# Kernel optimization log

Hardware: AMD Instinct MI355X
Metric: run time of the kernel (lower is better)

Reference implementation:

```python
"""Hybrid decoder block over all SEQ positions at once.

16 learned meta tokens (Hymba style) are prepended to the sequence. Each layer is one
pre-norm mixer sub-layer. A single combined input projection feeds two parallel causal
branches, each widened Mamba-style with a SiLU gate path:
  A) a multi-scale causal pooling mixer (PoolFormer style): trailing means over 2/4/8/16
     positions per channel group, minus the token, per-group linear map, per-channel scale;
  B) a chunked gated DeltaNet (Qwen3-Next style): short causal conv on q/k/v, L2-normalised
     q/k, per-head decay and beta, gated RMSNorm on the output.
Each branch is projected to D_MODEL, the branches are merged with per-channel sigmoid gates
(Griffin style), then one output projection and a residual add. A final RMSNorm follows and
the meta-token positions are dropped.

Inputs: x (BATCH, SEQ, D_MODEL) float32 plus learned parameters (stacked over DEPTH).
Output: (BATCH, SEQ, D_MODEL).
"""
import jax
import jax.numpy as jnp
from jax import lax
import numpy as np

D_MODEL = 2048
BATCH = 4
SEQ = 2048
DEPTH = 1

N_META = 16
POOL_GROUPS = 4
POOL_WINDOWS = (2, 4, 8, 16)
POOL_WIDTH = D_MODEL // 2
POOL_GROUP_DIM = POOL_WIDTH // POOL_GROUPS
DN_HEADS = 16
DN_HEAD_DIM = 128
DN_WIDTH = DN_HEADS * DN_HEAD_DIM
CONV_WIDTH = 4
CHUNK = 64
NORM_EPS = 1e-6
IN_SPLIT_SIZES = (POOL_WIDTH, POOL_WIDTH, DN_WIDTH, DN_WIDTH, DN_WIDTH, DN_WIDTH, DN_HEADS, DN_HEADS, D_MODEL, D_MODEL)
IN_COLS = 2 * POOL_WIDTH + 4 * DN_WIDTH + 2 * DN_HEADS + 2 * D_MODEL


def rmsnorm(x, w):
    xf = x.astype(jnp.float32)
    y = xf * lax.rsqrt(jnp.mean(xf * xf, axis=-1, keepdims=True) + NORM_EPS)
    return (y * w.astype(jnp.float32)).astype(x.dtype)


def l2norm(x):
    return x * lax.rsqrt(jnp.sum(x * x, axis=-1, keepdims=True) + NORM_EPS)


def causal_multiscale_pool(u, mix_w, scale):
    Bsz, L, _ = u.shape
    uf = u.astype(jnp.float32)
    csum = jnp.concatenate([jnp.zeros((Bsz, 1, POOL_WIDTH), jnp.float32), jnp.cumsum(uf, axis=1)], axis=1)
    t = jnp.arange(1, L + 1)
    pooled = []
    for gi, w in enumerate(POOL_WINDOWS):
        c = csum[..., gi * POOL_GROUP_DIM:(gi + 1) * POOL_GROUP_DIM]
        lag = jnp.pad(c, ((0, 0), (w, 0), (0, 0)))[:, :L + 1]
        cnt = jnp.minimum(t, w).astype(jnp.float32)[None, :, None]
        pooled.append((c[:, 1:] - lag[:, 1:]) / cnt)
    pooled = jnp.concatenate(pooled, axis=-1) - uf
    pooled = pooled.reshape(Bsz, L, POOL_GROUPS, POOL_GROUP_DIM)
    mixed = jnp.einsum('blgc,gcd->blgd', pooled, mix_w.astype(jnp.float32)).reshape(Bsz, L, POOL_WIDTH)
    return mixed * scale.astype(jnp.float32)


def causal_depthwise_conv_silu(x, w):
    K = w.shape[0]
    L = x.shape[1]
    xp = jnp.pad(x, ((0, 0), (K - 1, 0), (0, 0)))
    y = xp[:, K - 1:K - 1 + L] * w[K - 1]
    for kk in range(K - 1):
        y = y + xp[:, kk:kk + L] * w[kk]
    return jax.nn.silu(y)


def chunk_gated_delta_rule(q, k, v, beta, g):
    Bsz, Lp, H, Dk = q.shape
    Dv = v.shape[-1]
    N = Lp // CHUNK

    def to_chunks(t):
        return jnp.moveaxis(t.reshape((Bsz, N, CHUNK) + t.shape[2:]), 3, 1)

    q, k, v, beta, g = to_chunks(q), to_chunks(k), to_chunks(v), to_chunks(beta), to_chunks(g)
    gcum = jnp.cumsum(g, axis=-1)
    causal = jnp.tril(jnp.ones((CHUNK, CHUNK), bool))
    strict = jnp.tril(jnp.ones((CHUNK, CHUNK), bool), -1)
    diff = gcum[..., :, None] - gcum[..., None, :]
    decay = jnp.where(causal, jnp.exp(jnp.where(causal, diff, 0.0)), 0.0)
    k_beta = k * beta[..., None]
    v_beta = v * beta[..., None]
    lmat = jnp.where(strict, jnp.einsum('bhncd,bhnsd->bhncs', k_beta, k) * decay, 0.0)
    eye = jnp.eye(CHUNK, dtype=jnp.float32)
    tmat = lax.linalg.triangular_solve(eye + lmat, jnp.broadcast_to(eye, lmat.shape), left_side=True, lower=True)
    u_c = jnp.einsum('bhncs,bhnsd->bhncd', tmat, v_beta)
    w_c = jnp.einsum('bhncs,bhnsd->bhncd', tmat, k_beta * jnp.exp(gcum)[..., None])
    qk = jnp.where(causal, jnp.einsum('bhncd,bhnsd->bhncs', q, k) * decay, 0.0)
    q_dec = q * jnp.exp(gcum)[..., None]
    k_dec = k * jnp.exp(gcum[..., -1:] - gcum)[..., None]
    g_last = jnp.exp(gcum[..., -1])

    def step(S, xs):
        u_i, w_i, q_i, k_i, qk_i, gl_i = xs
        v_new = u_i - jnp.einsum('bhcd,bhde->bhce', w_i, S)
        o_i = jnp.einsum('bhcd,bhde->bhce', q_i, S) + jnp.einsum('bhcs,bhse->bhce', qk_i, v_new)
        S = S * gl_i[..., None, None] + jnp.einsum('bhcd,bhce->bhde', k_i, v_new)
        return S, o_i

    xs = tuple(jnp.moveaxis(t, 2, 0) for t in (u_c, w_c, q_dec, k_dec, qk, g_last))
    S0 = jnp.zeros((Bsz, H, Dk, Dv), jnp.float32)
    _, o = lax.scan(step, S0, xs)
    o = jnp.transpose(o, (1, 0, 3, 2, 4))
    return o.reshape(Bsz, Lp, H, Dv)


def gated_deltanet_branch(q, k, v, z, b, a, conv_w, A_log, dt_bias, norm_w):
    Bsz, L, _ = q.shape
    qkv = causal_depthwise_conv_silu(jnp.concatenate([q, k, v], axis=-1), conv_w)
    q, k, v = jnp.split(qkv.astype(jnp.float32), 3, axis=-1)
    heads = lambda t: t.reshape(Bsz, L, DN_HEADS, DN_HEAD_DIM)
    q = l2norm(heads(q)) * (DN_HEAD_DIM ** -0.5)
    k = l2norm(heads(k))
    v = heads(v)
    beta = jax.nn.sigmoid(b.astype(jnp.float32))
    g = -jnp.exp(A_log.astype(jnp.float32)) * jax.nn.softplus(a.astype(jnp.float32) + dt_bias.astype(jnp.float32))
    pad = (-N_META) % CHUNK
    front = lambda t: jnp.pad(t, ((0, 0), (pad, 0)) + ((0, 0),) * (t.ndim - 2))
    o = chunk_gated_delta_rule(front(q), front(k), front(v), front(beta), front(g))[:, pad:]
    o = rmsnorm(o, norm_w) * jax.nn.silu(heads(z.astype(jnp.float32)))
    return o.reshape(Bsz, L, DN_WIDTH)


def hybrid_layer(h, norm_w, w_in, conv_w, A_log, dt_bias, pool_mix, pool_scale, dn_norm_w, w_pool_out, w_dn_out, w_o):
    xn = rmsnorm(h, norm_w)
    proj = xn @ w_in
    splits = np.cumsum(IN_SPLIT_SIZES[:-1]).tolist()
    u_pool, z_pool, q, k, v, z_dn, b, a, gate_pool, gate_dn = jnp.split(proj, splits, axis=-1)
    y_pool = (causal_multiscale_pool(u_pool, pool_mix, pool_scale) * jax.nn.silu(z_pool.astype(jnp.float32))).astype(h.dtype)
    y_dn = gated_deltanet_branch(q, k, v, z_dn, b, a, conv_w, A_log, dt_bias, dn_norm_w).astype(h.dtype)
    merged = jax.nn.sigmoid(gate_pool) * (y_pool @ w_pool_out) + jax.nn.sigmoid(gate_dn) * (y_dn @ w_dn_out)
    return h + merged @ w_o


def setup_inputs(seed: int = 0) -> dict:
    key = jax.random.key(seed)
    ks = jax.random.split(key, 14)
    nrm = jax.random.normal
    x = nrm(ks[0], (BATCH, SEQ, D_MODEL), jnp.float32)
    meta_tokens = nrm(ks[1], (N_META, D_MODEL), jnp.float32)
    norm_w = 1.0 + 0.02 * nrm(ks[2], (DEPTH, D_MODEL), jnp.float32)
    w_in = nrm(ks[3], (DEPTH, D_MODEL, IN_COLS), jnp.float32) * D_MODEL ** -0.5
    conv_w = nrm(ks[4], (DEPTH, CONV_WIDTH, 3 * DN_WIDTH), jnp.float32) * CONV_WIDTH ** -0.5
    A_log = jnp.log(jax.random.uniform(ks[5], (DEPTH, DN_HEADS), jnp.float32, minval=1.0, maxval=16.0))
    dt = jnp.exp(jax.random.uniform(ks[6], (DEPTH, DN_HEADS), jnp.float32, minval=float(np.log(1e-3)), maxval=float(np.log(1e-1))))
    dt_bias = dt + jnp.log(-jnp.expm1(-dt))
    pool_mix = nrm(ks[7], (DEPTH, POOL_GROUPS, POOL_GROUP_DIM, POOL_GROUP_DIM), jnp.float32) * POOL_GROUP_DIM ** -0.5
    pool_scale = 1.0 + 0.02 * nrm(ks[8], (DEPTH, POOL_WIDTH), jnp.float32)
    dn_norm_w = 1.0 + 0.02 * nrm(ks[9], (DEPTH, DN_HEAD_DIM), jnp.float32)
    w_pool_out = nrm(ks[10], (DEPTH, POOL_WIDTH, D_MODEL), jnp.float32) * POOL_WIDTH ** -0.5
    w_dn_out = nrm(ks[11], (DEPTH, DN_WIDTH, D_MODEL), jnp.float32) * DN_WIDTH ** -0.5
    w_o = nrm(ks[12], (DEPTH, D_MODEL, D_MODEL), jnp.float32) * D_MODEL ** -0.5
    final_norm_w = 1.0 + 0.02 * nrm(ks[13], (D_MODEL,), jnp.float32)
    return {"x": x, "meta_tokens": meta_tokens, "norm_w": norm_w, "w_in": w_in, "conv_w": conv_w,
            "A_log": A_log, "dt_bias": dt_bias, "pool_mix": pool_mix, "pool_scale": pool_scale,
            "dn_norm_w": dn_norm_w, "w_pool_out": w_pool_out, "w_dn_out": w_dn_out, "w_o": w_o,
            "final_norm_w": final_norm_w}


def reference(x, meta_tokens, norm_w, w_in, conv_w, A_log, dt_bias, pool_mix, pool_scale, dn_norm_w, w_pool_out, w_dn_out, w_o, final_norm_w):
    Bsz = x.shape[0]
    meta = jnp.broadcast_to(meta_tokens.astype(x.dtype)[None], (Bsz, N_META, D_MODEL))
    h = jnp.concatenate([meta, x], axis=1)
    for i in range(DEPTH):
        h = hybrid_layer(h, norm_w[i], w_in[i], conv_w[i], A_log[i], dt_bias[i], pool_mix[i], pool_scale[i],
                         dn_norm_w[i], w_pool_out[i], w_dn_out[i], w_o[i])
    return rmsnorm(h[:, N_META:], final_norm_w)
```

## Files before the change

kernel.hip:

```cpp
#define MIX 0
#include <hip/hip_runtime.h>
#include <cstdint>
#include <cstdio>

typedef unsigned short bf16_t;
__device__ __forceinline__ float bf2f(bf16_t v) { return __uint_as_float(((unsigned)v) << 16); }
__device__ __forceinline__ bf16_t f2bf(float f) { unsigned u = __float_as_uint(f); return (bf16_t)((u + 0x7fffu + ((u >> 16) & 1u)) >> 16); }
__device__ __forceinline__ float sigmoidf_(float x) { return 1.f / (1.f + __expf(-x)); }
__device__ __forceinline__ float siluf_(float x) { return x / (1.f + __expf(-x)); }
__device__ __forceinline__ float softplusf_(float x) { return x > 20.f ? x : log1pf(__expf(x)); }

constexpr int DM = 2048, NB = 4, SEQ = 2048, NMETA = 16, LEXT = SEQ + NMETA;
constexpr int PW = 1024, PGD = 256, NH = 16, HD = 128, DNW = 2048, CHUNK = 64, NCH = 33, PADF = 48;
constexpr int INC = 14368;
constexpr int C_U = 0, C_ZP = 1024, C_Q = 2048, C_ZD = 8192, C_B = 10240, C_GP = 10272;
constexpr int MTOK = NB * SEQ;
constexpr int MROWS = MTOK + NMETA;
constexpr int MPAD = 8448;
constexpr int NPAD1 = 14592;
constexpr int YLD = 3072;
constexpr float EPS = 1e-6f;
constexpr int NUNITS = NB * NH * NCH;

constexpr size_t MiB = 1u << 20;
// ... 554 lines not shown
        int r = it;
        if (r < I_IN) { const int nblk = INC / 32, kb = r / nblk, nb = r % nblk, n0 = 32 * nb;
            const int dn0 = n0 < C_B ? n0 : (n0 < C_GP ? 14336 + (n0 - C_B) : n0 - 32);
            p0_transpose_item(a.in[3], INC, 64 * kb, n0, WinT, DM, dn0, 0, scr, F.lane); continue; } r -= I_IN;
        if (r < I_PO) { const int nblk = DM / 32, kb = r / nblk, nb = r % nblk; p0_transpose_item(a.in[10], DM, 64 * kb, 32 * nb, W2T, YLD, 32 * nb, 0, scr, F.lane); continue; } r -= I_PO;
        if (r < I_DN) { const int nblk = DM / 32, kb = r / nblk, nb = r % nblk; p0_transpose_item(a.in[11], DM, 64 * kb, 32 * nb, W2T, YLD, 32 * nb, 1024, scr, F.lane); continue; } r -= I_DN;
        if (r < I_WO) { const int nblk = DM / 32, kb = r / nblk, nb = r % nblk; p0_transpose_item(a.in[12], DM, 64 * kb, 32 * nb, WoT, DM, 32 * nb, 0, scr, F.lane); continue; } r -= I_WO;
        { const int g = r / 32, rr = r % 32, kb = rr / 8, nb = rr % 8;
          p0_transpose_item(a.in[7] + (size_t)g * PGD * PGD, PGD, 64 * kb, 32 * nb, MixT + (size_t)g * PGD * PGD, PGD, 32 * nb, 0, scr, F.lane); }
    }
    const float* nw = a.in[2];
    for (int r = gw; r < MPAD + (NPAD1 - INC); r += NGW) {
        if (r >= MROWS) { bf16_t* o = r < MPAD ? XN + (size_t)r * DM : WinT + (size_t)(INC + (r - MPAD)) * DM;
#pragma unroll
            for (int j = 0; j < 4; ++j) *(v4u*)(o + 8 * F.lane + 512 * j) = (v4u){0u, 0u, 0u, 0u};
            continue; }
        const float* src = r < MTOK ? a.in[0] + (size_t)r * DM : a.in[1] + (size_t)(r - MTOK) * DM;
        f32x4 v[8]; float s = 0.f;
#pragma unroll
        for (int j = 0; j < 8; ++j) { v[j] = *(const f32x4*)(src + 4 * F.lane + 256 * j); s += (v[j].x * v[j].x + v[j].y * v[j].y) + (v[j].z * v[j].z + v[j].w * v[j].w); }
        const float rs = rsqrtf(wave_sum(s) * (1.f / DM) + EPS);
        unsigned long long* o8 = (unsigned long long*)(XN + (size_t)r * DM) + F.lane;
#pragma unroll
        for (int j = 0; j < 8; ++j) { const f32x4 w = *(const f32x4*)(nw + 4 * F.lane + 256 * j);
            o8[64 * j] = (unsigned long long)pk2(v[j].x * rs * w.x, v[j].y * rs * w.y) | ((unsigned long long)pk2(v[j].z * rs * w.z, v[j].w * rs * w.w) << 32); }
    }
}

__device__ __forceinline__ void p2_pool(Frame& F, const Args& a) {
    const bf16_t* U = (const bf16_t*)(a.ws + WS_U); bf16_t* PO = (bf16_t*)(a.ws + WS_POOLED);
    const int gt = F.vcu * 512 + F.tid, NT = F.G * 512;
    for (int idx = gt; idx < MTOK * (PW / 8); idx += NT) {
        const int m = idx >> 7, c8 = (idx & 127) * 8, b = m >> 11, t = m & 2047, p = t + NMETA, win = 2 << (c8 >> 8);
        float s[8];
#pragma unroll
        for (int j = 0; j < 8; ++j) s[j] = 0.f;
        for (int w = 0; w < win; ++w) { const int pp = p - w;
            pg8::f32x4 x0, x1; pg8::unpack8(*(const pg8::u32x4*)(U + (size_t)ext_row(b, pp) * 1024 + c8), x0, x1);
#pragma unroll
            for (int j = 0; j < 4; ++j) { s[j] += x0[j]; s[4 + j] += x1[j]; } }
        pg8::f32x4 u0, u1; pg8::unpack8(*(const pg8::u32x4*)(U + (size_t)m * 1024 + c8), u0, u1);
        const float inv = 1.f / (float)win;
        pg8::f32x4 r0, r1;
#pragma unroll
        for (int j = 0; j < 4; ++j) { r0[j] = s[j] * inv - u0[j]; r1[j] = s[4 + j] * inv - u1[j]; }
        *(pg8::u32x4*)(PO + (size_t)m * 1024 + c8) = pg8::pack8(r0, r1);
    }
}
__device__ __forceinline__ void p2_chunk_prep_simple(Frame& F, const Args& a) {
    const bf16_t* QKV = (const bf16_t*)(a.ws + WS_QKV); const float* BA = (const float*)(a.ws + WS_BA);
    const float *conv_w = a.in[4], *A_log = a.in[5], *dt_bias = a.in[6];
    bf16_t *NW = (bf16_t*)(a.ws + WS_CH_NW), *UU = (bf16_t*)(a.ws + WS_CH_U), *QD = (bf16_t*)(a.ws + WS_CH_QD), *KDT = (bf16_t*)(a.ws + WS_CH_KDT), *QK = (bf16_t*)(a.ws + WS_CH_QK);
    float* GL = (float*)(a.ws + WS_CH_GL);
    LAS float* sm = (LAS float*)(F.lds + RING_OFF);
    LAS float *q = sm, *k = q + 8192, *v = k + 8192, *Am = v + 8192, *Tm = Am + 4096;
    LAS float *beta = (LAS float*)(F.lds + XTRA_OFF), *gc = beta + 64;
    const int tid = F.tid, lane = F.lane, wv = F.wave;
    for (int cu = F.vcu; cu < NUNITS; cu += F.G) {
        const int n = cu % NCH, bh = cu / NCH, h = bh % NH, b = bh / NH, p0 = CHUNK * n - PADF;
        for (int idx = tid; idx < 64 * 384; idx += 512) {
            const int i = idx / 384, c3 = idx % 384, which = c3 >> 7, d = c3 & 127, col = which * 2048 + h * HD + d, p = p0 + i;
            float val = 0.f;
            if (p >= 0) { float s = 0.f;
                for (int kk = 0; kk < 4; ++kk) { const int pp = p - 3 + kk; if (pp >= 0) s += conv_w[kk * 6144 + col] * bf2f(QKV[(size_t)ext_row(b, pp) * 6144 + col]); }
                val = siluf_(s); }
            (which == 0 ? q : which == 1 ? k : v)[i * 128 + d] = val;
        }
        if (tid < 64) { const int p = p0 + tid; float be = 0.f, g = 0.f;
            if (p >= 0) { const int r = ext_row(b, p); be = sigmoidf_(BA[(size_t)r * 32 + h]); g = -__expf(A_log[h]) * softplusf_(BA[(size_t)r * 32 + 16 + h] + dt_bias[h]); }
            beta[tid] = be; gc[tid] = g; }
        __syncthreads();
        if (tid == 0) { float s = 0.f; for (int i = 0; i < 64; ++i) { s += gc[i]; gc[i] = s; } }
        for (int r = wv; r < 128; r += 8) {
            LAS float* row = (r < 64 ? q + r * 128 : k + (r - 64) * 128);
            const float a0 = row[lane], a1 = row[lane + 64];
            const float rs = rsqrtf(wave_sum(a0 * a0 + a1 * a1) + EPS) * (r < 64 ? 0.08838834764831845f : 1.f);
            row[lane] = a0 * rs; row[lane + 64] = a1 * rs;
        }
        __syncthreads();
        bf16_t* oQK = QK + (size_t)cu * 4096;
        for (int idx = tid; idx < 4096; idx += 512) {
            const int i = idx >> 6, j = idx & 63; float akk = 0.f, aqk = 0.f;
            if (j <= i) { for (int d = 0; d < 128; ++d) { const float kj = k[j * 128 + d]; akk += k[i * 128 + d] * kj; aqk += q[i * 128 + d] * kj; }
                const float dec = __expf(gc[i] - gc[j]); akk *= beta[i] * dec; aqk *= dec; }
            Am[idx] = j < i ? akk : 0.f; oQK[idx] = f2bf(j <= i ? aqk : 0.f);
        }
        __syncthreads();
        if (tid < 64) { const int c = tid;
            for (int i = 0; i < 64; ++i) { float s = (i == c) ? 1.f : 0.f; for (int j = c; j < i; ++j) s -= Am[i * 64 + j] * Tm[j * 64 + c]; Tm[i * 64 + c] = (i >= c) ? s : 0.f; } }
        __syncthreads();
        bf16_t *oNW = NW + (size_t)cu * 8192, *oU = UU + (size_t)cu * 8192, *oQD = QD + (size_t)cu * 8192, *oKDT = KDT + (size_t)cu * 8192;
        const float gl = gc[63];
        for (int idx = tid; idx < 8192; idx += 512) {
            const int i = idx >> 7, d = idx & 127; float su = 0.f, sw = 0.f;
            for (int j = 0; j <= i; ++j) { const float t = Tm[i * 64 + j] * beta[j]; su += t * v[j * 128 + d]; sw += t * __expf(gc[j]) * k[j * 128 + d]; }
            oU[d * 64 + i] = f2bf(su); oNW[idx] = f2bf(-sw);
            oQD[idx] = f2bf(q[idx] * __expf(gc[i]));
            oKDT[d * 64 + i] = f2bf(k[idx] * __expf(gl - gc[i]));
        }
        if (tid == 0) GL[cu] = __expf(gl);
        __syncthreads();
    }
}

typedef short bf16x8_t __attribute__((ext_vector_type(8)));
typedef unsigned u32x2_t __attribute__((ext_vector_type(2)));
__device__ __forceinline__ u32x2_t pack4bf(f32x4 v) { u32x2_t r; r.x = pg8::cvt_pk_bf16(v[0], v[1]); r.y = pg8::cvt_pk_bf16(v[2], v[3]); return r; }

constexpr int QS_LD = 272, KT_LD = 144, AM_LD = 68;
constexpr int L_QS = 0, L_KS = 17408, L_KT = 34816, L_VT = 53248, L_AM = 71680, L_TM = 89088, L_TB = 106496, L_TW = 115712, L_XS = 124928;
static_assert(L_XS + 3 * 1152 <= RING_BYTES, "chunk-prep LDS map");
__device__ __forceinline__ void p2_chunk_prep_fast(Frame& F, const Args& a) {
    const bf16_t* QKV = (const bf16_t*)(a.ws + WS_QKV); const float* BA = (const float*)(a.ws + WS_BA);
    const float *conv_w = a.in[4], *A_log = a.in[5], *dt_bias = a.in[6];
    bf16_t *NW = (bf16_t*)(a.ws + WS_CH_NW), *UT = (bf16_t*)(a.ws + WS_CH_U), *QD = (bf16_t*)(a.ws + WS_CH_QD), *KDT = (bf16_t*)(a.ws + WS_CH_KDT), *QK = (bf16_t*)(a.ws + WS_CH_QK);
    float* GL = (float*)(a.ws + WS_CH_GL);
    LAS unsigned char* L = F.lds + RING_OFF;
    LAS float *Am = (LAS float*)(L + L_AM), *Tm = (LAS float*)(L + L_TM);
    LAS float *beta = (LAS float*)(F.lds + XTRA_OFF), *gc = beta + 64;
    const int tid = F.tid, lane = F.lane, w = F.wave, fr = lane & 15, fq = lane >> 4;
    for (int cu = F.vcu; cu < NUNITS; cu += F.G) {
        const int n = cu % NCH, bh = cu / NCH, h = bh % NH, b = bh / NH, p0 = CHUNK * n - PADF;
#pragma unroll 1
        for (int it = 0; it < 6; ++it) {
            const int item = tid + 512 * it, which = it >> 1, i = (item >> 4) & 63, d8 = (item & 15) * 8, col = which * 2048 + h * HD + d8, p = p0 + i;
            float v[8];
#pragma unroll
            for (int j = 0; j < 8; ++j) v[j] = 0.f;
            if (p >= 0) {
#pragma unroll
                for (int kk = 0; kk < 4; ++kk) { const int pp = p - 3 + kk;
                    if (pp >= 0) { pg8::f32x4 x0, x1; pg8::unpack8(*(const pg8::u32x4*)(QKV + (size_t)ext_row(b, pp) * 6144 + col), x0, x1);
                        const f32x4 w0 = *(const f32x4*)(conv_w + kk * 6144 + col), w1 = *(const f32x4*)(conv_w + kk * 6144 + col + 4);
#pragma unroll
                        for (int j = 0; j < 4; ++j) { v[j] += w0[j] * x0[j]; v[4 + j] += w1[j] * x1[j]; } } }
#pragma unroll
                for (int j = 0; j < 8; ++j) v[j] = siluf_(v[j]);
            }
            if (which < 2) { float ss = 0.f;
#pragma unroll
                for (int j = 0; j < 8; ++j) ss += v[j] * v[j];
                ss += __shfl_xor(ss, 1); ss += __shfl_xor(ss, 2); ss += __shfl_xor(ss, 4); ss += __shfl_xor(ss, 8);
                const float rs = rsqrtf(ss + EPS) * (which == 0 ? 0.08838834764831845f : 1.f);
#pragma unroll
                for (int j = 0; j < 8; ++j) v[j] *= rs; }
            const pg8::u32x4 pk = pg8::pack8((f32x4){v[0], v[1], v[2], v[3]}, (f32x4){v[4], v[5], v[6], v[7]});
            if (which < 2) *(LAS pg8::u32x4*)(L + (which == 0 ? L_QS : L_KS) + i * QS_LD + d8 * 2) = pk;
            if (which >= 1) { LAS unsigned char* T = L + (which == 1 ? L_KT : L_VT) + i * 2;
                const unsigned pw[4] = {pk.x, pk.y, pk.z, pk.w};
#pragma unroll
                for (int j = 0; j < 4; ++j) { *(LAS bf16_t*)(T + (d8 + 2 * j) * KT_LD) = (bf16_t)(pw[j] & 0xffffu); *(LAS bf16_t*)(T + (d8 + 2 * j + 1) * KT_LD) = (bf16_t)(pw[j] >> 16); } }
        }
        if (w == 7) {
            const int p = p0 + lane; float be = 0.f, g = 0.f;
            if (p >= 0) { const int r = ext_row(b, p); be = sigmoidf_(BA[(size_t)r * 32 + h]); g = -__expf(A_log[h]) * softplusf_(BA[(size_t)r * 32 + 16 + h] + dt_bias[h]); }
#pragma unroll
            for (int o = 1; o < 64; o <<= 1) { const float t = __shfl_up(g, o); if (lane >= o) g += t; }
            beta[lane] = be; gc[lane] = g;
        }
        __syncthreads();
        const float gl = gc[63];
        {
            const int kind = w >> 2, ti = w & 3;
            bf16x8_t af[4];
#pragma unroll
            for (int ks = 0; ks < 4; ++ks) af[ks] = *(const LAS bf16x8_t*)(L + L_KS + (16 * ti + fr) * QS_LD + (32 * ks + 8 * fq) * 2);
            bf16_t* oQK = QK + (size_t)cu * 4096;
#pragma unroll
            for (int tj = 0; tj < 4; ++tj) {
                if (kind == 0) {
                    if (tj > ti) continue;
                    f32x4 acc = (f32x4){0.f, 0.f, 0.f, 0.f};
#pragma unroll
                    for (int ks = 0; ks < 4; ++ks) acc = __builtin_amdgcn_mfma_f32_16x16x32_bf16(af[ks], *(const LAS bf16x8_t*)(L + L_KS + (16 * tj + fr) * QS_LD + (32 * ks + 8 * fq) * 2), acc, 0, 0, 0);
                    const int j = 16 * tj + fr; const float gj = gc[j];
#pragma unroll
                    for (int r = 0; r < 4; ++r) { const int i = 16 * ti + 4 * fq + r; Am[i * AM_LD + j] = j < i ? acc[r] * beta[i] * __expf(gc[i] - gj) : 0.f; }
                } else {
                    const int i = 16 * tj + fr; u32x2_t o = (u32x2_t){0u, 0u};
                    if (tj >= ti) {
                        f32x4 acc = (f32x4){0.f, 0.f, 0.f, 0.f};
#pragma unroll
                        for (int ks = 0; ks < 4; ++ks) acc = __builtin_amdgcn_mfma_f32_16x16x32_bf16(af[ks], *(const LAS bf16x8_t*)(L + L_QS + (16 * tj + fr) * QS_LD + (32 * ks + 8 * fq) * 2), acc, 0, 0, 0);
                        const float gi = gc[i];
#pragma unroll
                        for (int r = 0; r < 4; ++r) { const int j = 16 * ti + 4 * fq + r; acc[r] = j <= i ? acc[r] * __expf(gi - gc[j]) : 0.f; }
                        o = pack4bf(acc);
                    }
                    *(u32x2_t*)(oQK + i * 64 + 16 * ti + 4 * fq) = o;
                }
            }
        }
        __syncthreads();
        if (w == 0) {
            const int ab = fq, c = fr; float t[16];
#pragma unroll
            for (int r = 0; r < 16; ++r) { float s = (r == c) ? 1.f : 0.f;
#pragma unroll
                for (int m4 = 0; m4 < (r + 3) / 4; ++m4) { const f32x4 av = *(const LAS f32x4*)(Am + (16 * ab + r) * AM_LD + 16 * ab + 4 * m4);
#pragma unroll
                    for (int j = 0; j < 4; ++j) if (4 * m4 + j < r) s -= av[j] * t[4 * m4 + j]; }
                t[r] = s; Tm[(16 * ab + r) * AM_LD + 16 * ab + c] = s; }
        } else {
            bf16_t *oQD = QD + (size_t)cu * 8192, *oKDT = KDT + (size_t)cu * 8192;
            for (int idx = tid - 64; idx < 2048; idx += 448) {
                if (idx < 1024) { const int i = idx >> 4, d8 = (idx & 15) * 8; pg8::f32x4 x0, x1; pg8::unpack8(*(const LAS pg8::u32x4*)(L + L_QS + i * QS_LD + d8 * 2), x0, x1);
                    const float e = __expf(gc[i]); *(pg8::u32x4*)(oQD + i * 128 + d8) = pg8::pack8(x0 * e, x1 * e); }
                else { const int id = idx - 1024, d = id >> 3, i8 = (id & 7) * 8; pg8::f32x4 x0, x1; pg8::unpack8(*(const LAS pg8::u32x4*)(L + L_KT + d * KT_LD + i8 * 2), x0, x1);
#pragma unroll
                    for (int j = 0; j < 4; ++j) { x0[j] *= __expf(gl - gc[i8 + j]); x1[j] *= __expf(gl - gc[i8 + 4 + j]); }
                    *(pg8::u32x4*)(oKDT + d * 64 + i8) = pg8::pack8(x0, x1); }
            }
            if (tid == 64) GL[cu] = __expf(gl);
        }
        __syncthreads();
#pragma unroll
        for (int dd = 1; dd < 4; ++dd) {
            if (w < 4 - dd) {
                const int bb = w, ab = w + dd;
                f32x4 acc = (f32x4){0.f, 0.f, 0.f, 0.f};
                for (int c = bb; c < ab; ++c)
#pragma unroll
                    for (int ks = 0; ks < 4; ++ks) acc = __builtin_amdgcn_mfma_f32_16x16x4f32(Am[(16 * ab + fr) * AM_LD + 16 * c + 4 * ks + fq], Tm[(16 * c + 4 * ks + fq) * AM_LD + 16 * bb + fr], acc, 0, 0, 0);
                LAS float* Xs = (LAS float*)(L + L_XS + w * 1152);
#pragma unroll
                for (int r = 0; r < 4; ++r) Xs[(4 * fq + r) * 17 + fr] = acc[r];
                f32x4 acc2 = (f32x4){0.f, 0.f, 0.f, 0.f};
#pragma unroll
                for (int ks = 0; ks < 4; ++ks) acc2 = __builtin_amdgcn_mfma_f32_16x16x4f32(Tm[(16 * ab + fr) * AM_LD + 16 * ab + 4 * ks + fq], Xs[(4 * ks + fq) * 17 + fr], acc2, 0, 0, 0);
#pragma unroll
                for (int r = 0; r < 4; ++r) Tm[(16 * ab + 4 * fq + r) * AM_LD + 16 * bb + fr] = -acc2[r];
            }
            __syncthreads();
        }
        { const int i = tid >> 3, j8 = (tid & 7) * 8; f32x4 t0 = *(const LAS f32x4*)(Tm + i * AM_LD + j8), t1 = *(const LAS f32x4*)(Tm + i * AM_LD + j8 + 4); f32x4 b0, b1, w0, w1;
#pragma unroll
            for (int j = 0; j < 4; ++j) { const int ja = j8 + j, jb = j8 + 4 + j; const float ba = beta[ja], bb = beta[jb];
                b0[j] = ja <= i ? t0[j] * ba : 0.f; b1[j] = jb <= i ? t1[j] * bb : 0.f; w0[j] = b0[j] * __expf(gc[ja]); w1[j] = b1[j] * __expf(gc[jb]); }
            *(LAS pg8::u32x4*)(L + L_TB + i * KT_LD + j8 * 2) = pg8::pack8(b0, b1); *(LAS pg8::u32x4*)(L + L_TW + i * KT_LD + j8 * 2) = pg8::pack8(w0, w1); }
        __syncthreads();
        {
            bf16_t *oU = UT + (size_t)cu * 8192, *oNW = NW + (size_t)cu * 8192;
            bf16x8_t vf[2], kf[2];
#pragma unroll
            for (int ks = 0; ks < 2; ++ks) { vf[ks] = *(const LAS bf16x8_t*)(L + L_VT + (16 * w + fr) * KT_LD + (32 * ks + 8 * fq) * 2); kf[ks] = *(const LAS bf16x8_t*)(L + L_KT + (16 * w + fr) * KT_LD + (32 * ks + 8 * fq) * 2); }
#pragma unroll
            for (int mi = 0; mi < 4; ++mi) {
                f32x4 au = (f32x4){0.f, 0.f, 0.f, 0.f}, aw = (f32x4){0.f, 0.f, 0.f, 0.f};
#pragma unroll
                for (int ks = 0; ks < 2; ++ks) {
                    au = __builtin_amdgcn_mfma_f32_16x16x32_bf16(*(const LAS bf16x8_t*)(L + L_TB + (16 * mi + fr) * KT_LD + (32 * ks + 8 * fq) * 2), vf[ks], au, 0, 0, 0);
                    aw = __builtin_amdgcn_mfma_f32_16x16x32_bf16(kf[ks], *(const LAS bf16x8_t*)(L + L_TW + (16 * mi + fr) * KT_LD + (32 * ks + 8 * fq) * 2), aw, 0, 0, 0);
                }
                *(u32x2_t*)(oU + (16 * w + fr) * 64 + 16 * mi + 4 * fq) = pack4bf(au);
                *(u32x2_t*)(oNW + (16 * mi + fr) * 128 + 16 * w + 4 * fq) = pack4bf(-aw);
            }
        }
        __syncthreads();
    }
}

__device__ __forceinline__ void p3_scan_simple(Frame& F, const Args& a) {
    const bf16_t *NW = (const bf16_t*)(a.ws + WS_CH_NW), *UU = (const bf16_t*)(a.ws + WS_CH_U), *QD = (const bf16_t*)(a.ws + WS_CH_QD), *KDT = (const bf16_t*)(a.ws + WS_CH_KDT), *QK = (const bf16_t*)(a.ws + WS_CH_QK);
    const float* GL = (const float*)(a.ws + WS_CH_GL); bf16_t* O = (bf16_t*)(a.ws + WS_O);
    LAS float* sm = (LAS float*)(F.lds + RING_OFF);
    LAS float *nw = sm, *qd = sm + 8192, *kd = sm + 16384, *vn = sm + 24576;
    const int tid = F.tid, e = (tid >> 6) * 32 + (tid & 31), half = (tid >> 5) & 1, db = 64 * half; const bool act = tid < 256;
    for (int bh = F.vcu; bh < NB * NH; bh += F.G) {
        const int h = bh % NH, b = bh / NH;
        float S[64];
#pragma unroll
        for (int d = 0; d < 64; ++d) S[d] = 0.f;
        for (int n = 0; n < NCH; ++n) {
            const int cu = bh * NCH + n;
            for (int idx = tid; idx < 8192; idx += 512) { nw[idx] = bf2f(NW[(size_t)cu * 8192 + idx]); qd[idx] = bf2f(QD[(size_t)cu * 8192 + idx]);
                const int d = idx >> 6, i = idx & 63; kd[i * 128 + d] = bf2f(KDT[(size_t)cu * 8192 + idx]); }
            __syncthreads();
            const float gl = GL[cu];
            if (act) for (int i = 0; i < 64; ++i) { float s = 0.f;
#pragma unroll
                for (int d = 0; d < 64; ++d) s += nw[i * 128 + db + d] * S[d];
                s += __shfl_xor(s, 32); s += bf2f(UU[(size_t)cu * 8192 + e * 64 + i]);
                if (half == 0) vn[i * 128 + e] = s; }
            __syncthreads();
            if (act) {
                if (n > 0) for (int i = 0; i < 64; ++i) { float s = 0.f;
#pragma unroll
                    for (int d = 0; d < 64; ++d) s += qd[i * 128 + db + d] * S[d];
                    s += __shfl_xor(s, 32);
                    for (int j = 0; j <= i; ++j) s += bf2f(QK[(size_t)cu * 4096 + i * 64 + j]) * vn[j * 128 + e];
                    if (half == 0) O[(size_t)(b * SEQ + 64 * (n - 1) + i) * DNW + h * HD + e] = f2bf(s); }
#pragma unroll
                for (int d = 0; d < 64; ++d) S[d] *= gl;
                for (int i = 0; i < 64; ++i) { const float vi = vn[i * 128 + e];
#pragma unroll
                    for (int d = 0; d < 64; ++d) S[d] += kd[i * 128 + db + d] * vi; }
            }
            __syncthreads();
        }
    }
}


struct ScanOps { bf16x8_t nw[4], qd[4], qk[2], kd[2]; u32x2_t ut; float gl; };
constexpr int ST_LD = 272, VT_LD = 144;
__device__ __forceinline__ void p3_scan_fast(Frame& F, const Args& a) {
    const bf16_t *NW = (const bf16_t*)(a.ws + WS_CH_NW), *UT = (const bf16_t*)(a.ws + WS_CH_U), *QD = (const bf16_t*)(a.ws + WS_CH_QD), *KDT = (const bf16_t*)(a.ws + WS_CH_KDT), *QK = (const bf16_t*)(a.ws + WS_CH_QK);
    const float* GL = (const float*)(a.ws + WS_CH_GL); bf16_t* O = (bf16_t*)(a.ws + WS_O); float* GL2 = (float*)(a.ws + WS_CTL) + 1024;
    LAS unsigned char* ST = F.lds + RING_OFF; LAS unsigned char* VT = ST + 32 * ST_LD;
    const int w = F.wave, lane = F.lane, fr = lane & 15, fq = lane >> 4, mt = w >> 1, nt = w & 1;
    for (int unit = F.vcu; unit < NB * NH * 4; unit += F.G) {
        const int bh = unit >> 2, s = unit & 3, h = bh % NH, b = bh / NH;
        f32x4 accS[2] = {(f32x4){0.f, 0.f, 0.f, 0.f}, (f32x4){0.f, 0.f, 0.f, 0.f}};
        for (int i = F.tid; i < 32 * ST_LD / 4; i += 512) ((LAS unsigned*)ST)[i] = 0u;
        __syncthreads();
#define SCAN_LOAD(ops, n_) do { const size_t cu_ = (size_t)(bh * NCH + (n_)); \
        _Pragma("unroll") for (int ks = 0; ks < 4; ++ks) { (ops).nw[ks] = *(const bf16x8_t*)(NW + cu_ * 8192 + (16 * mt + fr) * 128 + 32 * ks + 8 * fq); (ops).qd[ks] = *(const bf16x8_t*)(QD + cu_ * 8192 + (16 * mt + fr) * 128 + 32 * ks + 8 * fq); } \
        _Pragma("unroll") for (int ks = 0; ks < 2; ++ks) { (ops).qk[ks] = *(const bf16x8_t*)(QK + cu_ * 4096 + (16 * mt + fr) * 64 + 32 * ks + 8 * fq); (ops).kd[ks] = *(const bf16x8_t*)(KDT + cu_ * 8192 + (16 * w + fr) * 64 + 32 * ks + 8 * fq); } \
        (ops).ut = *(const u32x2_t*)(UT + cu_ * 8192 + (32 * s + 16 * nt + fr) * 64 + 16 * mt + 4 * fq); (ops).gl = GL[cu_]; } while (0)
#define SCAN_STEP(ops, n_) do { \
        f32x4 accV = (f32x4){__uint_as_float((ops).ut.x << 16), __uint_as_float((ops).ut.x & 0xffff0000u), __uint_as_float((ops).ut.y << 16), __uint_as_float((ops).ut.y & 0xffff0000u)}; \
        f32x4 accO = (f32x4){0.f, 0.f, 0.f, 0.f}; \
        _Pragma("unroll") for (int ks = 0; ks < 4; ++ks) { const bf16x8_t bS = *(const LAS bf16x8_t*)(ST + (16 * nt + fr) * ST_LD + (32 * ks + 8 * fq) * 2); \
            accV = __builtin_amdgcn_mfma_f32_16x16x32_bf16((ops).nw[ks], bS, accV, 0, 0, 0); accO = __builtin_amdgcn_mfma_f32_16x16x32_bf16((ops).qd[ks], bS, accO, 0, 0, 0); } \
        *(LAS u32x2_t*)(VT + (16 * nt + fr) * VT_LD + (16 * mt + 4 * fq) * 2) = pack4bf(accV); \
        __syncthreads(); \
        _Pragma("unroll") for (int ks = 0; ks < 2; ++ks) { const bf16x8_t bV = *(const LAS bf16x8_t*)(VT + (16 * nt + fr) * VT_LD + (32 * ks + 8 * fq) * 2); \
            accO = __builtin_amdgcn_mfma_f32_16x16x32_bf16((ops).qk[ks], bV, accO, 0, 0, 0); } \
        if ((n_) > 0) { bf16_t* op = O + (size_t)(b * SEQ + 64 * ((n_) - 1) + 16 * mt + 4 * fq) * DNW + h * HD + 32 * s + 16 * nt + fr; \
            _Pragma("unroll") for (int r = 0; r < 4; ++r) op[(size_t)r * DNW] = f2bf(accO[r]); } \
        _Pragma("unroll") for (int n2 = 0; n2 < 2; ++n2) { accS[n2] = accS[n2] * (ops).gl; \
            _Pragma("unroll") for (int ks = 0; ks < 2; ++ks) { const bf16x8_t bV = *(const LAS bf16x8_t*)(VT + (16 * n2 + fr) * VT_LD + (32 * ks + 8 * fq) * 2); \
                accS[n2] = __builtin_amdgcn_mfma_f32_16x16x32_bf16((ops).kd[ks], bV, accS[n2], 0, 0, 0); } \
            *(LAS u32x2_t*)(ST + (16 * n2 + fr) * ST_LD + (16 * w + 4 * fq) * 2) = pack4bf(accS[n2]); } \
        __syncthreads(); } while (0)
        unsigned dummy = 0u, tchA = 0u, tchB = 0u; constexpr int PF = 3;
        const unsigned char* tbase; { const int t = F.tid; size_t off;
            if (t < 128) off = WS_CH_NW + (size_t)t * 128; else if (t < 256) off = WS_CH_QD + (size_t)(t - 128) * 128; else if (t < 384) off = WS_CH_KDT + (size_t)(t - 256) * 128;
            else if (t < 448) off = WS_CH_QK + (size_t)(t - 384) * 128; else off = WS_CH_U + (size_t)s * 4096 + (size_t)(t - 448) * 128;
            tbase = a.ws + off; }
        const size_t tstride = F.tid < 384 ? 16384 : (F.tid < 448 ? 8192 : 16384);
#define SCAN_TOUCH(n_, tch) do { dummy += tch; if (F.tid < 480 && (n_) + PF < NCH) tch = __builtin_nontemporal_load((const unsigned*)(tbase + (size_t)(bh * NCH + (n_) + PF) * tstride)); } while (0)
        ScanOps opA, opB;
        if (F.tid < 480) { dummy += __builtin_nontemporal_load((const unsigned*)(tbase + (size_t)(bh * NCH + 1) * tstride)); dummy += __builtin_nontemporal_load((const unsigned*)(tbase + (size_t)(bh * NCH + 2) * tstride)); }
        SCAN_LOAD(opA, 0);
        for (int n = 0; n < NCH; n += 2) {
            if (n + 1 < NCH) SCAN_LOAD(opB, n + 1);
            SCAN_TOUCH(n, tchA);
            SCAN_STEP(opA, n);
            if (n + 1 < NCH) { if (n + 2 < NCH) SCAN_LOAD(opA, n + 2); SCAN_TOUCH(n + 1, tchB); SCAN_STEP(opB, n + 1); }
        }
        if (dummy == 0x9e3779b9u && tchA == 0x7f4a7c15u && tchB == 0x1234567u) GL2[0] = 1.f;
#undef SCAN_TOUCH
#undef SCAN_LOAD
#undef SCAN_STEP
    }
}

__device__ __forceinline__ void p3b_gnorm(Frame& F, const Args& a) {
    const bf16_t *O = (const bf16_t*)(a.ws + WS_O), *SZD = (const bf16_t*)(a.ws + WS_SZD); bf16_t* Y = (bf16_t*)(a.ws + WS_Y); const float* w = a.in[9];
    const int gw = F.vcu * NWAVES + F.wave, NGW = F.G * NWAVES, lane = F.lane;
    const float w0 = w[2 * lane], w1 = w[2 * lane + 1];
    for (int it = gw; it < MTOK * NH; it += NGW) {
        const size_t base = (size_t)(it >> 4) * DNW + (it & 15) * HD + 2 * lane, yb = (size_t)(it >> 4) * YLD + 1024 + (it & 15) * HD + 2 * lane;
        const unsigned ov = *(const unsigned*)(O + base), zv = *(const unsigned*)(SZD + base);
        const float a0 = __uint_as_float(ov << 16), a1 = __uint_as_float(ov & 0xffff0000u);
        const float rs = rsqrtf(wave_sum(a0 * a0 + a1 * a1) * (1.f / HD) + EPS);
        *(unsigned*)(Y + yb) = pk2(a0 * rs * w0 * __uint_as_float(zv << 16), a1 * rs * w1 * __uint_as_float(zv & 0xffff0000u));
    }
}

__device__ __forceinline__ void p6_final(Frame& F, const Args& a) {
    const float* w = a.in[13]; float* out = a.out;
    const int gw = F.vcu * NWAVES + F.wave, NGW = F.G * NWAVES;
    for (int r = gw; r < MTOK; r += NGW) {
        float* row = out + (size_t)r * DM;
        f32x4 v[8]; float s = 0.f;
#pragma unroll
        for (int j = 0; j < 8; ++j) { v[j] = *(const f32x4*)(row + 4 * F.lane + 256 * j); s += (v[j].x * v[j].x + v[j].y * v[j].y) + (v[j].z * v[j].z + v[j].w * v[j].w); }
        const float rs = rsqrtf(wave_sum(s) * (1.f / DM) + EPS);
#pragma unroll
        for (int j = 0; j < 8; ++j) { const f32x4 ww = *(const f32x4*)(w + 4 * F.lane + 256 * j); *(f32x4*)(row + 4 * F.lane + 256 * j) = v[j] * rs * ww; }
    }
}

struct PoolMixOrder {
    int G, c;
    __device__ bool next(int i, pg8::Unit& u) const { const int L = i * G + c; if (L >= 128) return false; u.pm = L >> 2; u.pn = L & 3; u.aoff = (L & 3) * 256; u.boff = 0; u.nt = 4; u.mode = 0; return true; }
};
struct MergeOrder {
    pg8::StaticOrder so;
    __device__ bool next(int i, pg8::Unit& u) const { if (!so.next(i >> 1, u)) return false; if ((i & 1) == 0) { u.nt = 16; u.mode = 0; } else { u.aoff = 1024; u.boff = 1024; u.nt = 32; u.mode = 1; } return true; }
};

constexpr int NPHASE = 8;
__global__ void __launch_bounds__(NWAVES * 64, 2) mega_fwd(Args args) {
    extern __shared__ __attribute__((aligned(16))) unsigned char lds[];
    Frame F;
    F.lds = (LAS unsigned char*)lds;
    F.tid = threadIdx.x; F.lane = F.tid & 63; F.wave = __builtin_amdgcn_readfirstlane(F.tid >> 6);
    F.G = gridDim.x; { const int bx = blockIdx.x; F.vcu = (F.G % 8 == 0) ? (bx % 8) * (F.G / 8) + bx / 8 : bx; }
    unsigned char* ws = args.ws;
    for (int u = F.tid; u < (LDS_BYTES - LDSCTL_OFF) / 4; u += NWAVES * 64) ((LAS unsigned*)(F.lds + LDSCTL_OFF))[u] = 0u;
    __syncthreads();
    const int lo = args.ph_lo, hi = args.ph_hi;
    XcdBarrier bar; bar.bar = (unsigned*)(ws + WS_CTL) + CW_BAR; bar.x = 0; bar.st = nullptr;
    if (hi - lo > 1 || DUP_MASK) bar = xcd_barrier_post((unsigned*)(ws + WS_CTL) + CW_BAR, (volatile LAS unsigned*)(F.lds + MISC_OFF) + 8);
#define DUP(k) ((DUP_MASK >> (k)) & 1)
#define PHASE(k, ...) do { if (lo <= (k) && (k) < hi) { __VA_ARGS__ if (DUP(k)) { xcd_barrier(bar); __VA_ARGS__ } if ((k) + 1 < hi) xcd_barrier(bar); } } while (0)
    PHASE(0, p0_prologue(F, args););
    PHASE(1, {
        pg8::Gemm g{(const bf16_t*)(ws + WS_XN), (const bf16_t*)(ws + WS_WINT), DM, DM}; pg8::StaticOrder S; S.init(MPAD / 256, NPAD1 / 256, DM / 64, F.G, (int)blockIdx.x);
        pg8::EpiProj E{(bf16_t*)(ws + WS_U), (bf16_t*)(ws + WS_SZP), (bf16_t*)(ws + WS_QKV), (bf16_t*)(ws + WS_SZD), (bf16_t*)(ws + WS_GATES), (float*)(ws + WS_BA)};
        pg8::gemm_phase<pg8::EpiProj, pg8::StaticOrder, true>(F.lds + RING_OFF, g, S, E); });
    PHASE(2, p2_pool(F, args); if (SIMPLE_PREP) p2_chunk_prep_simple(F, args); else p2_chunk_prep_fast(F, args););
    PHASE(3, if (SIMPLE_SCAN) p3_scan_simple(F, args); else p3_scan_fast(F, args););
    PHASE(4, {
        p3b_gnorm(F, args);
        pg8::Gemm g{(const bf16_t*)(ws + WS_POOLED), (const bf16_t*)(ws + WS_MIXT), PW, PGD}; PoolMixOrder S{F.G, F.vcu};
        pg8::EpiPoolMix E{(bf16_t*)(ws + WS_Y), (const bf16_t*)(ws + WS_SZP), args.in[8]};
        pg8::gemm_phase<pg8::EpiPoolMix, PoolMixOrder, false>(F.lds + RING_OFF, g, S, E); });
    PHASE(5, {
        pg8::Gemm g{(const bf16_t*)(ws + WS_Y), (const bf16_t*)(ws + WS_W2T), YLD, YLD}; MergeOrder S; S.so.init(MTOK / 256, DM / 256, 0, F.G, (int)blockIdx.x);
        pg8::EpiMerge E{(const bf16_t*)(ws + WS_GATES), (bf16_t*)(ws + WS_MERGED)};
        pg8::gemm_phase<pg8::EpiMerge, MergeOrder, false>(F.lds + RING_OFF, g, S, E); });
    PHASE(6, {
        pg8::Gemm g{(const bf16_t*)(ws + WS_MERGED), (const bf16_t*)(ws + WS_WOT), DM, DM}; pg8::StaticOrder S; S.init(MTOK / 256, DM / 256, DM / 64, F.G, (int)blockIdx.x);
        pg8::EpiResid E{args.in[0], args.out};
        pg8::gemm_phase<pg8::EpiResid, pg8::StaticOrder, false>(F.lds + RING_OFF, g, S, E); });
    PHASE(7, p6_final(F, args););
#undef PHASE
#undef DUP
}
#ifndef MIX
#define MIX 0
#endif
#ifndef NAIVE_MASK
#define NAIVE_MASK 0
#endif
#ifndef FUSE
#define FUSE 1
#endif
extern "C" void kernel_launch(void* const* d_in, const int* in_sizes, int n_in, void* d_out, int out_size, void* d_ws, size_t ws_size, hipStream_t stream) {
    static int grid = 0;
    if (grid == 0) {
        if (n_in != 14 || in_sizes[0] != MTOK * DM || out_size != MTOK * DM || ws_size < WS_END) { fprintf(stderr, "kernel_launch: unexpected shapes / workspace (%zu < %zu); nothing launched\n", ws_size, (size_t)WS_END); grid = -1; return; }
        int dev = 0, cus = 0;
        if (hipGetDevice(&dev) != hipSuccess || hipDeviceGetAttribute(&cus, hipDeviceAttributeMultiprocessorCount, dev) != hipSuccess) { grid = -1; return; }
        if (hipFuncSetAttribute((const void*)mega_fwd, hipFuncAttributeMaxDynamicSharedMemorySize, LDS_BYTES) != hipSuccess) { fprintf(stderr, "kernel_launch: hipFuncSetAttribute failed\n"); grid = -1; return; }
#if MIX
        if (hipFuncSetAttribute((const void*)nv_chunk_prep, hipFuncAttributeMaxDynamicSharedMemorySize, 140 * 1024) != hipSuccess) { grid = -1; return; }
#endif
        (void)hipGetLastError();
        grid = cus;
    }
    if (grid < 0) return;
    if (hipMemsetAsync((char*)d_ws + WS_CTL, 0, CTL_ZERO_BYTES, stream) != hipSuccess) return;
    Args a{};
    for (int i = 0; i < 14; ++i) a.in[i] = (const float*)d_in[i];
    a.out = (float*)d_out; a.ws = (unsigned char*)d_ws;
#if !MIX
    a.ph_lo = 0; a.ph_hi = NPHASE;
    hipLaunchKernelGGL(mega_fwd, dim3(grid), dim3(NWAVES * 64), LDS_BYTES, stream, a);
#else
    const float *x = a.in[0], *meta = a.in[1], *norm_w = a.in[2], *w_in = a.in[3], *conv_w = a.in[4], *A_log = a.in[5], *dt_bias = a.in[6], *pool_mix = a.in[7], *pool_scale = a.in[8],
                *dn_norm_w = a.in[9], *w_pool_out = a.in[10], *w_dn_out = a.in[11], *w_o = a.in[12], *final_norm_w = a.in[13];
    unsigned char* ws = (unsigned char*)d_ws; float* out = (float*)d_out;
    bf16_t *XN = (bf16_t*)(ws + WS_XN), *U = (bf16_t*)(ws + WS_U), *SZP = (bf16_t*)(ws + WS_SZP), *QKV = (bf16_t*)(ws + WS_QKV), *SZD = (bf16_t*)(ws + WS_SZD), *GATES = (bf16_t*)(ws + WS_GATES);
    float* BA = (float*)(ws + WS_BA);
    bf16_t *Y = (bf16_t*)(ws + WS_Y), *PO = (bf16_t*)(ws + WS_POOLED), *O = (bf16_t*)(ws + WS_O), *MG = (bf16_t*)(ws + WS_MERGED);
    bf16_t *cNW = (bf16_t*)(ws + WS_CH_NW), *cU = (bf16_t*)(ws + WS_CH_U), *cQD = (bf16_t*)(ws + WS_CH_QD), *cKDT = (bf16_t*)(ws + WS_CH_KDT), *cQK = (bf16_t*)(ws + WS_CH_QK);
    float* cGL = (float*)(ws + WS_CH_GL);
    int s = 0;
    while (s < NPHASE) {
        if (!((NAIVE_MASK >> s) & 1)) {
            int e = s + 1;
            if (FUSE) while (e < NPHASE && !((NAIVE_MASK >> e) & 1)) ++e;
            a.ph_lo = s; a.ph_hi = e;
            hipLaunchKernelGGL(mega_fwd, dim3(grid), dim3(NWAVES * 64), LDS_BYTES, stream, a);
            s = e; continue;
        }
        switch (s) {
        case 0: nv_prep<<<1024, 256, 0, stream>>>(x, meta, norm_w, XN); break;
        case 1: nv_gemm<EpiProj><<<dim3((INC + 127) / 128, (MROWS + 127) / 128), 256, 0, stream>>>(XN, DM, w_in, INC, MROWS, INC, DM, EpiProj{U, SZP, QKV, SZD, GATES, BA}); break;
        case 2: nv_pool<<<MTOK * PW / 256, 256, 0, stream>>>(U, PO);
                nv_chunk_prep<<<NUNITS, 256, 140 * 1024, stream>>>(QKV, BA, conv_w, A_log, dt_bias, cNW, cU, cQD, cKDT, cQK, cGL); break;
        case 3: nv_chunk_scan<<<NB * NH, 128, 0, stream>>>(cNW, cU, cQD, cKDT, cQK, cGL, O); break;
        case 4: nv_gnorm<<<MTOK * NH / 4, 256, 0, stream>>>(O, SZD, dn_norm_w, Y);
                for (int g = 0; g < 4; ++g)
                    nv_gemm<EpiPool><<<dim3(2, MTOK / 128), 256, 0, stream>>>(PO + g * PGD, PW, pool_mix + (size_t)g * PGD * PGD, PGD, MTOK, PGD, PGD, EpiPool{Y, SZP, pool_scale, g, 0});
                break;
        case 5: nv_gemm<EpiG2a><<<dim3(DM / 128, MTOK / 128), 256, 0, stream>>>(Y, YLD, w_pool_out, DM, MTOK, DM, PW, EpiG2a{out, GATES});
                nv_gemm<EpiG2b><<<dim3(DM / 128, MTOK / 128), 256, 0, stream>>>(Y + 1024, YLD, w_dn_out, DM, MTOK, DM, DNW, EpiG2b{out, GATES, MG}); break;
        case 6: nv_gemm<EpiG3><<<dim3(DM / 128, MTOK / 128), 256, 0, stream>>>(MG, DM, w_o, DM, MTOK, DM, DM, EpiG3{x, out}); break;
        case 7: nv_final<<<MTOK, 256, 0, stream>>>(out, final_norm_w); break;
        }
        ++s;
    }
#endif
}
```

Before: 1.204 ms.

## Specialize scan waves into V and O roles and deepen register prefetch

The chunked DeltaNet scan now splits its waves by role. Half the waves compute the corrected V tile from the NW operand, and the other half compute the output from the QD and QK operands. Each wave therefore loads only one A operand per chunk, which cuts global traffic and register pressure per wave. The two-deep register double buffer plus the separate nontemporal prefetch loads are replaced by a three-deep register pipeline. In exchange, the output waves run more MFMAs after the barrier, which may lengthen the serial per-chunk critical path.

```diff
diff --git a/kernel.hip b/kernel.hip
--- a/kernel.hip
+++ b/kernel.hip
@@ -880,56 +880,49 @@
 }
 
 
-struct ScanOps { bf16x8_t nw[4], qd[4], qk[2], kd[2]; u32x2_t ut; float gl; };
+struct ScanOps { bf16x8_t a[4], qk[2], kd[2]; u32x2_t ut[2]; float gl; };
 constexpr int ST_LD = 272, VT_LD = 144;
 __device__ __forceinline__ void p3_scan_fast(Frame& F, const Args& a) {
     const bf16_t *NW = (const bf16_t*)(a.ws + WS_CH_NW), *UT = (const bf16_t*)(a.ws + WS_CH_U), *QD = (const bf16_t*)(a.ws + WS_CH_QD), *KDT = (const bf16_t*)(a.ws + WS_CH_KDT), *QK = (const bf16_t*)(a.ws + WS_CH_QK);
-    const float* GL = (const float*)(a.ws + WS_CH_GL); bf16_t* O = (bf16_t*)(a.ws + WS_O); float* GL2 = (float*)(a.ws + WS_CTL) + 1024;
+    const float* GL = (const float*)(a.ws + WS_CH_GL); bf16_t* O = (bf16_t*)(a.ws + WS_O);
     LAS unsigned char* ST = F.lds + RING_OFF; LAS unsigned char* VT = ST + 32 * ST_LD;
-    const int w = F.wave, lane = F.lane, fr = lane & 15, fq = lane >> 4, mt = w >> 1, nt = w & 1;
+    const int w = F.wave, lane = F.lane, fr = lane & 15, fq = lane >> 4, mt = w & 3; const bool vw = w < 4;
     for (int unit = F.vcu; unit < NB * NH * 4; unit += F.G) {
         const int bh = unit >> 2, s = unit & 3, h = bh % NH, b = bh / NH;
         f32x4 accS[2] = {(f32x4){0.f, 0.f, 0.f, 0.f}, (f32x4){0.f, 0.f, 0.f, 0.f}};
         for (int i = F.tid; i < 32 * ST_LD / 4; i += 512) ((LAS unsigned*)ST)[i] = 0u;
         __syncthreads();
+        const bf16_t* Asrc = vw ? NW : QD;
 #define SCAN_LOAD(ops, n_) do { const size_t cu_ = (size_t)(bh * NCH + (n_)); \
-        _Pragma("unroll") for (int ks = 0; ks < 4; ++ks) { (ops).nw[ks] = *(const bf16x8_t*)(NW + cu_ * 8192 + (16 * mt + fr) * 128 + 32 * ks + 8 * fq); (ops).qd[ks] = *(const bf16x8_t*)(QD + cu_ * 8192 + (16 * mt + fr) * 128 + 32 * ks + 8 * fq); } \
-        _Pragma("unroll") for (int ks = 0; ks < 2; ++ks) { (ops).qk[ks] = *(const bf16x8_t*)(QK + cu_ * 4096 + (16 * mt + fr) * 64 + 32 * ks + 8 * fq); (ops).kd[ks] = *(const bf16x8_t*)(KDT + cu_ * 8192 + (16 * w + fr) * 64 + 32 * ks + 8 * fq); } \
-        (ops).ut = *(const u32x2_t*)(UT + cu_ * 8192 + (32 * s + 16 * nt + fr) * 64 + 16 * mt + 4 * fq); (ops).gl = GL[cu_]; } while (0)
+        _Pragma("unroll") for (int ks = 0; ks < 4; ++ks) (ops).a[ks] = *(const bf16x8_t*)(Asrc + cu_ * 8192 + (16 * mt + fr) * 128 + 32 * ks + 8 * fq); \
+        _Pragma("unroll") for (int ks = 0; ks < 2; ++ks) (ops).kd[ks] = *(const bf16x8_t*)(KDT + cu_ * 8192 + (16 * w + fr) * 64 + 32 * ks + 8 * fq); \
+        if (vw) { _Pragma("unroll") for (int n2 = 0; n2 < 2; ++n2) (ops).ut[n2] = *(const u32x2_t*)(UT + cu_ * 8192 + (32 * s + 16 * n2 + fr) * 64 + 16 * mt + 4 * fq); } \
+        else { _Pragma("unroll") for (int ks = 0; ks < 2; ++ks) (ops).qk[ks] = *(const bf16x8_t*)(QK + cu_ * 4096 + (16 * mt + fr) * 64 + 32 * ks + 8 * fq); } \
+        (ops).gl = GL[cu_]; } while (0)
 #define SCAN_STEP(ops, n_) do { \
-        f32x4 accV = (f32x4){__uint_as_float((ops).ut.x << 16), __uint_as_float((ops).ut.x & 0xffff0000u), __uint_as_float((ops).ut.y << 16), __uint_as_float((ops).ut.y & 0xffff0000u)}; \
-        f32x4 accO = (f32x4){0.f, 0.f, 0.f, 0.f}; \
-        _Pragma("unroll") for (int ks = 0; ks < 4; ++ks) { const bf16x8_t bS = *(const LAS bf16x8_t*)(ST + (16 * nt + fr) * ST_LD + (32 * ks + 8 * fq) * 2); \
-            accV = __builtin_amdgcn_mfma_f32_16x16x32_bf16((ops).nw[ks], bS, accV, 0, 0, 0); accO = __builtin_amdgcn_mfma_f32_16x16x32_bf16((ops).qd[ks], bS, accO, 0, 0, 0); } \
-        *(LAS u32x2_t*)(VT + (16 * nt + fr) * VT_LD + (16 * mt + 4 * fq) * 2) = pack4bf(accV); \
+        f32x4 acc[2]; \
+        if (vw) { _Pragma("unroll") for (int n2 = 0; n2 < 2; ++n2) acc[n2] = (f32x4){__uint_as_float((ops).ut[n2].x << 16), __uint_as_float((ops).ut[n2].x & 0xffff0000u), __uint_as_float((ops).ut[n2].y << 16), __uint_as_float((ops).ut[n2].y & 0xffff0000u)}; } \
+        else { acc[0] = (f32x4){0.f, 0.f, 0.f, 0.f}; acc[1] = acc[0]; } \
+        _Pragma("unroll") for (int ks = 0; ks < 4; ++ks) _Pragma("unroll") for (int n2 = 0; n2 < 2; ++n2) \
+            acc[n2] = __builtin_amdgcn_mfma_f32_16x16x32_bf16((ops).a[ks], *(const LAS bf16x8_t*)(ST + (16 * n2 + fr) * ST_LD + (32 * ks + 8 * fq) * 2), acc[n2], 0, 0, 0); \
+        if (vw) { _Pragma("unroll") for (int n2 = 0; n2 < 2; ++n2) *(LAS u32x2_t*)(VT + (16 * n2 + fr) * VT_LD + (16 * mt + 4 * fq) * 2) = pack4bf(acc[n2]); } \
         __syncthreads(); \
-        _Pragma("unroll") for (int ks = 0; ks < 2; ++ks) { const bf16x8_t bV = *(const LAS bf16x8_t*)(VT + (16 * nt + fr) * VT_LD + (32 * ks + 8 * fq) * 2); \
-            accO = __builtin_amdgcn_mfma_f32_16x16x32_bf16((ops).qk[ks], bV, accO, 0, 0, 0); } \
-        if ((n_) > 0) { bf16_t* op = O + (size_t)(b * SEQ + 64 * ((n_) - 1) + 16 * mt + 4 * fq) * DNW + h * HD + 32 * s + 16 * nt + fr; \
-            _Pragma("unroll") for (int r = 0; r < 4; ++r) op[(size_t)r * DNW] = f2bf(accO[r]); } \
+        bf16x8_t bV[2][2]; \
+        _Pragma("unroll") for (int n2 = 0; n2 < 2; ++n2) _Pragma("unroll") for (int ks = 0; ks < 2; ++ks) bV[n2][ks] = *(const LAS bf16x8_t*)(VT + (16 * n2 + fr) * VT_LD + (32 * ks + 8 * fq) * 2); \
+        if (!vw) { _Pragma("unroll") for (int n2 = 0; n2 < 2; ++n2) _Pragma("unroll") for (int ks = 0; ks < 2; ++ks) acc[n2] = __builtin_amdgcn_mfma_f32_16x16x32_bf16((ops).qk[ks], bV[n2][ks], acc[n2], 0, 0, 0); \
+            if ((n_) > 0) { bf16_t* op = O + (size_t)(b * SEQ + 64 * ((n_) - 1) + 16 * mt + 4 * fq) * DNW + h * HD + 32 * s + fr; \
+                _Pragma("unroll") for (int n2 = 0; n2 < 2; ++n2) _Pragma("unroll") for (int r = 0; r < 4; ++r) op[(size_t)r * DNW + 16 * n2] = f2bf(acc[n2][r]); } } \
         _Pragma("unroll") for (int n2 = 0; n2 < 2; ++n2) { accS[n2] = accS[n2] * (ops).gl; \
-            _Pragma("unroll") for (int ks = 0; ks < 2; ++ks) { const bf16x8_t bV = *(const LAS bf16x8_t*)(VT + (16 * n2 + fr) * VT_LD + (32 * ks + 8 * fq) * 2); \
-                accS[n2] = __builtin_amdgcn_mfma_f32_16x16x32_bf16((ops).kd[ks], bV, accS[n2], 0, 0, 0); } \
+            _Pragma("unroll") for (int ks = 0; ks < 2; ++ks) accS[n2] = __builtin_amdgcn_mfma_f32_16x16x32_bf16((ops).kd[ks], bV[n2][ks], accS[n2], 0, 0, 0); \
             *(LAS u32x2_t*)(ST + (16 * n2 + fr) * ST_LD + (16 * w + 4 * fq) * 2) = pack4bf(accS[n2]); } \
         __syncthreads(); } while (0)
-        unsigned dummy = 0u, tchA = 0u, tchB = 0u; constexpr int PF = 3;
-        const unsigned char* tbase; { const int t = F.tid; size_t off;
-            if (t < 128) off = WS_CH_NW + (size_t)t * 128; else if (t < 256) off = WS_CH_QD + (size_t)(t - 128) * 128; else if (t < 384) off = WS_CH_KDT + (size_t)(t - 256) * 128;
-            else if (t < 448) off = WS_CH_QK + (size_t)(t - 384) * 128; else off = WS_CH_U + (size_t)s * 4096 + (size_t)(t - 448) * 128;
-            tbase = a.ws + off; }
-        const size_t tstride = F.tid < 384 ? 16384 : (F.tid < 448 ? 8192 : 16384);
-#define SCAN_TOUCH(n_, tch) do { dummy += tch; if (F.tid < 480 && (n_) + PF < NCH) tch = __builtin_nontemporal_load((const unsigned*)(tbase + (size_t)(bh * NCH + (n_) + PF) * tstride)); } while (0)
-        ScanOps opA, opB;
-        if (F.tid < 480) { dummy += __builtin_nontemporal_load((const unsigned*)(tbase + (size_t)(bh * NCH + 1) * tstride)); dummy += __builtin_nontemporal_load((const unsigned*)(tbase + (size_t)(bh * NCH + 2) * tstride)); }
-        SCAN_LOAD(opA, 0);
-        for (int n = 0; n < NCH; n += 2) {
-            if (n + 1 < NCH) SCAN_LOAD(opB, n + 1);
-            SCAN_TOUCH(n, tchA);
-            SCAN_STEP(opA, n);
-            if (n + 1 < NCH) { if (n + 2 < NCH) SCAN_LOAD(opA, n + 2); SCAN_TOUCH(n + 1, tchB); SCAN_STEP(opB, n + 1); }
-        }
-        if (dummy == 0x9e3779b9u && tchA == 0x7f4a7c15u && tchB == 0x1234567u) GL2[0] = 1.f;
-#undef SCAN_TOUCH
+        ScanOps opA, opB, opC;
+        SCAN_LOAD(opA, 0); SCAN_LOAD(opB, 1);
+        for (int n = 0; n < NCH; n += 3) {
+            SCAN_LOAD(opC, n + 2); SCAN_STEP(opA, n);
+            if (n + 3 < NCH) SCAN_LOAD(opA, n + 3); SCAN_STEP(opB, n + 1);
+            if (n + 4 < NCH) SCAN_LOAD(opB, n + 4); SCAN_STEP(opC, n + 2);
+        }
 #undef SCAN_LOAD
 #undef SCAN_STEP
     }
```

After: 1.151 ms. 1.05x faster.
